# Performance work log

Measured on AMD Instinct MI355X. Metric: run time of the kernel, lower is better.

Reference implementation:

```python
"""Hybrid bidirectional encoder trunk, DEPTH layers, applied to two request groups with shared weights.

Inputs: x_prompt (BATCH, SEQ, D_MODEL), x_sample (DEC_BATCH, DEC_SEQ, D_MODEL), plus weights.
Outputs: (y_prompt (BATCH, SEQ, D_MODEL), y_sample (DEC_BATCH, DEC_SEQ, D_MODEL)).
Even layers: chunked gMLP spatial gating (A) || differential attention (B) as parallel head groups.
Odd layers: windowed grouped-query attention with learned sink logits (C).
Every layer is followed by a squared-ReLU MLP. Sandwich RMSNorm around every sub-layer.
"""
import math
import jax, jax.numpy as jnp
from jax import lax

D_MODEL = 2048
BATCH = 16
SEQ = 2048
DEPTH = 4
DEC_BATCH = 2
DEC_SEQ = 16384

HEAD_DIM = 128
CHUNK = 128
Q_BLOCK = 128
A_GROUPS = D_MODEL // (2 * HEAD_DIM)
A_WIDTH = A_GROUPS * HEAD_DIM
B_HEADS = D_MODEL // (2 * HEAD_DIM)
B_QK_DIM = HEAD_DIM // 2
B_V_DIM = HEAD_DIM
B_QK_WIDTH = 2 * B_HEADS * B_QK_DIM
B_WIDTH = B_HEADS * B_V_DIM
AB_IN = 2 * A_WIDTH + 2 * B_QK_WIDTH + B_WIDTH
AB_OUT = A_WIDTH + B_WIDTH
C_HEADS = D_MODEL // HEAD_DIM
C_KV_HEADS = 4
C_GROUP = C_HEADS // C_KV_HEADS
C_WINDOW = 128
C_IN = (C_HEADS + 2 * C_KV_HEADS) * HEAD_DIM
C_OUT = C_HEADS * HEAD_DIM
D_FF = 4 * D_MODEL
ROPE_THETA = 500000.0
ROPE_FRACTION = 4
N_AB_LAYERS = (DEPTH + 1) // 2
N_C_LAYERS = DEPTH // 2
EPS = 1e-6


def rms_norm(x, g):
    xf = x.astype(jnp.float32)
    y = xf * lax.rsqrt(jnp.mean(xf * xf, axis=-1, keepdims=True) + EPS)
    return (y * g.astype(jnp.float32)).astype(x.dtype)


def partial_rope(x, rot_dim):
    S = x.shape[1]
    half = rot_dim // 2
    inv = ROPE_THETA ** (-jnp.arange(half, dtype=jnp.float32) / half)
    ang = jnp.arange(S, dtype=jnp.float32)[:, None] * inv[None, :]
    cos = jnp.cos(ang)[None, :, None, :].astype(x.dtype)
    sin = jnp.sin(ang)[None, :, None, :].astype(x.dtype)
    x1, x2, rest = x[..., :half], x[..., half:rot_dim], x[..., rot_dim:]
    return jnp.concatenate([x1 * cos - x2 * sin, x2 * cos + x1 * sin, rest], axis=-1)


def chunked_gmlp(u, v, vnorm_g, ws, bs):
    B, S, G, C = v.shape
    u = jax.nn.gelu(u)
    v = rms_norm(jax.nn.gelu(v), vnorm_g)
    vc = v.reshape(B, S // CHUNK, CHUNK, G, C)
    mixed = jnp.einsum('gpq,bnqgc->bnpgc', ws, vc) + bs.T[:, :, None]
    return (u * mixed.reshape(B, S, G, C)).reshape(B, S, G * C)


def diff_attention(q, k, v, lam, lam_init, subnorm_g):
    B, S, _, H, dk = q.shape
    dv = v.shape[-1]
    nq = S // Q_BLOCK
    qb = q.reshape(B, nq, Q_BLOCK, 2, H, dk).transpose(1, 0, 2, 3, 4, 5)
    scale = dk ** -0.5

    def block(qblk):
        s = jnp.einsum('bqihd,bkihd->bihqk', qblk, k).astype(jnp.float32) * scale
        p = jax.nn.softmax(s, axis=-1)
        a = p[:, 0] - lam * p[:, 1]
        return jnp.einsum('bhqk,bkhd->bqhd', a.astype(v.dtype), v)

    o = lax.map(block, qb)
    o = o.transpose(1, 0, 2, 3, 4).reshape(B, S, H, dv)
    o = rms_norm(o, subnorm_g) * (1.0 - lam_init)
    return o.reshape(B, S, H * dv)


def window_gqa_sink(q, k, v, sink):
    B, S, HQ, d = q.shape
    nb = S // CHUNK
    qb = q.reshape(B, nb, CHUNK, C_KV_HEADS, C_GROUP, d)

    def band(t):
        tp = jnp.pad(t, ((0, 0), (CHUNK, CHUNK), (0, 0), (0, 0)))
        tp = tp.reshape(B, nb + 2, CHUNK, C_KV_HEADS, d)
        return jnp.concatenate([tp[:, :-2], tp[:, 1:-1], tp[:, 2:]], axis=2)

    kb, vb = band(k), band(v)
    s = jnp.einsum('bnqkgd,bnjkd->bnkgqj', qb, kb).astype(jnp.float32) * (d ** -0.5)
    qpos = jnp.arange(nb)[:, None, None] * CHUNK + jnp.arange(CHUNK)[None, :, None]
    kpos = (jnp.arange(nb)[:, None, None] - 1) * CHUNK + jnp.arange(3 * CHUNK)[None, None, :]
    valid = (jnp.abs(kpos - qpos) <= C_WINDOW) & (kpos >= 0) & (kpos < S)
    s = jnp.where(valid[None, :, None, None], s, -jnp.inf)
    sink_l = sink.astype(jnp.float32).reshape(C_KV_HEADS, C_GROUP)[None, None, :, :, None, None]
    m = jnp.maximum(jnp.max(s, axis=-1, keepdims=True), sink_l)
    p = jnp.exp(s - m)
    p = p / (jnp.sum(p, axis=-1, keepdims=True) + jnp.exp(sink_l - m))
    o = jnp.einsum('bnkgqj,bnjkd->bnqkgd', p.astype(v.dtype), vb)
    return o.reshape(B, S, HQ * d)


def ab_mixer(h, w_in, w_out, vnorm_g, ws, bs, lam_vecs, subnorm_g, lam_init):
    B, S, _ = h.shape
    z = h @ w_in
    u, va, qd, kd, vd = jnp.split(
        z, [A_WIDTH, 2 * A_WIDTH, 2 * A_WIDTH + B_QK_WIDTH, 2 * A_WIDTH + 2 * B_QK_WIDTH], axis=-1)
    a_out = chunked_gmlp(u.reshape(B, S, A_GROUPS, HEAD_DIM), va.reshape(B, S, A_GROUPS, HEAD_DIM),
                         vnorm_g, ws, bs)
    rot = B_QK_DIM // ROPE_FRACTION
    q = partial_rope(qd.reshape(B, S, 2 * B_HEADS, B_QK_DIM), rot).reshape(B, S, 2, B_HEADS, B_QK_DIM)
    k = partial_rope(kd.reshape(B, S, 2 * B_HEADS, B_QK_DIM), rot).reshape(B, S, 2, B_HEADS, B_QK_DIM)
    lv = lam_vecs.astype(jnp.float32)
    lam = jnp.exp(jnp.sum(lv[0] * lv[1])) - jnp.exp(jnp.sum(lv[2] * lv[3])) + lam_init
    b_out = diff_attention(q, k, vd.reshape(B, S, B_HEADS, B_V_DIM), lam, lam_init, subnorm_g)
    return jnp.concatenate([a_out, b_out], axis=-1) @ w_out


def c_mixer(h, w_in, w_out, sink):
    B, S, _ = h.shape
    z = h @ w_in
    qd, kd, vd = jnp.split(z, [C_HEADS * HEAD_DIM, (C_HEADS + C_KV_HEADS) * HEAD_DIM], axis=-1)
    rot = HEAD_DIM // ROPE_FRACTION
    q = partial_rope(qd.reshape(B, S, C_HEADS, HEAD_DIM), rot)
    k = partial_rope(kd.reshape(B, S, C_KV_HEADS, HEAD_DIM), rot)
    v = vd.reshape(B, S, C_KV_HEADS, HEAD_DIM)
    return window_gqa_sink(q, k, v, sink) @ w_out


def trunk(x, norm_mix_pre, norm_mix_post, norm_mlp_pre, norm_mlp_post,
          w_in_ab, w_out_ab, a_vnorm, a_ws, a_bs, b_lambda, b_subnorm,
          w_in_c, w_out_c, c_sink, w_up, w_down):
    for i in range(DEPTH):
        h = rms_norm(x, norm_mix_pre[i])
        j = i // 2
        if i % 2 == 0:
            lam_init = 0.8 - 0.6 * math.exp(-0.3 * i)
            h = ab_mixer(h, w_in_ab[j], w_out_ab[j], a_vnorm[j], a_ws[j], a_bs[j],
                         b_lambda[j], b_subnorm[j], lam_init)
        else:
            h = c_mixer(h, w_in_c[j], w_out_c[j], c_sink[j])
        x = x + rms_norm(h, norm_mix_post[i])
        h = rms_norm(x, norm_mlp_pre[i])
        h = jnp.square(jax.nn.relu(h @ w_up[i])) @ w_down[i]
        x = x + rms_norm(h, norm_mlp_post[i])
    return x


def setup_inputs(seed: int = 0) -> dict:
    key = jax.random.key(seed)
    ks = jax.random.split(key, 20)
    f32 = jnp.float32
    nrm = lambda k, shape, scale: jax.random.normal(k, shape, f32) * scale
    return {
        'x_prompt': nrm(ks[0], (BATCH, SEQ, D_MODEL), 1.0),
        'x_sample': nrm(ks[1], (DEC_BATCH, DEC_SEQ, D_MODEL), 1.0),
        'norm_mix_pre': 1.0 + nrm(ks[2], (DEPTH, D_MODEL), 0.05),
        'norm_mix_post': 1.0 + nrm(ks[3], (DEPTH, D_MODEL), 0.05),
        'norm_mlp_pre': 1.0 + nrm(ks[4], (DEPTH, D_MODEL), 0.05),
        'norm_mlp_post': 1.0 + nrm(ks[5], (DEPTH, D_MODEL), 0.05),
        'w_in_ab': nrm(ks[6], (N_AB_LAYERS, D_MODEL, AB_IN), D_MODEL ** -0.5),
        'w_out_ab': nrm(ks[7], (N_AB_LAYERS, AB_OUT, D_MODEL), AB_OUT ** -0.5),
        'a_vnorm': 1.0 + nrm(ks[8], (N_AB_LAYERS, A_GROUPS, HEAD_DIM), 0.05),
        'a_ws': nrm(ks[9], (N_AB_LAYERS, A_GROUPS, CHUNK, CHUNK), CHUNK ** -0.5),
        'a_bs': 1.0 + nrm(ks[10], (N_AB_LAYERS, A_GROUPS, CHUNK), 0.1),
        'b_lambda': nrm(ks[11], (N_AB_LAYERS, 4, B_QK_DIM), 0.1),
        'b_subnorm': 1.0 + nrm(ks[12], (N_AB_LAYERS, B_V_DIM), 0.05),
        'w_in_c': nrm(ks[13], (N_C_LAYERS, D_MODEL, C_IN), D_MODEL ** -0.5),
        'w_out_c': nrm(ks[14], (N_C_LAYERS, C_OUT, D_MODEL), C_OUT ** -0.5),
        'c_sink': nrm(ks[15], (N_C_LAYERS, C_HEADS), 0.5),
        'w_up': nrm(ks[16], (DEPTH, D_MODEL, D_FF), D_MODEL ** -0.5),
        'w_down': nrm(ks[17], (DEPTH, D_FF, D_MODEL), D_FF ** -0.5),
    }


def reference(x_prompt, x_sample, norm_mix_pre, norm_mix_post, norm_mlp_pre, norm_mlp_post,
              w_in_ab, w_out_ab, a_vnorm, a_ws, a_bs, b_lambda, b_subnorm,
              w_in_c, w_out_c, c_sink, w_up, w_down):
    y_prompt = trunk(x_prompt, norm_mix_pre, norm_mix_post, norm_mlp_pre, norm_mlp_post,
                     w_in_ab, w_out_ab, a_vnorm, a_ws, a_bs, b_lambda, b_subnorm,
                     w_in_c, w_out_c, c_sink, w_up, w_down)
    y_sample = trunk(x_sample, norm_mix_pre, norm_mix_post, norm_mlp_pre, norm_mlp_post,
                     w_in_ab, w_out_ab, a_vnorm, a_ws, a_bs, b_lambda, b_subnorm,
                     w_in_c, w_out_c, c_sink, w_up, w_down)
    return (y_prompt, y_sample)
```

## Files before the change

### kernel.hip

```cpp
#include <hip/hip_runtime.h>
#include <hip/hip_bf16.h>
#include <cstdio>
#include <cstdint>
#include <cmath>
__device__ __forceinline__ int opaque_tid(int wv) { int t = (wv << 6) | (int)__builtin_amdgcn_mbcnt_hi(~0u, __builtin_amdgcn_mbcnt_lo(~0u, 0u)); asm volatile("" : "+v"(t)); return t; }
__device__ __forceinline__ int xor32_addr() { int a = (int)((__builtin_amdgcn_mbcnt_hi(~0u, __builtin_amdgcn_mbcnt_lo(~0u, 0u)) ^ 32u) << 2); asm volatile("" : "+v"(a)); return a; }
template <int K> __device__ __forceinline__ float xor_get(float v) {
    if constexpr (K < 32) return __builtin_bit_cast(float, __builtin_amdgcn_ds_swizzle(__builtin_bit_cast(int, v), (K << 10) | 0x1f));
    else return __builtin_bit_cast(float, __builtin_amdgcn_ds_bpermute(xor32_addr(), __builtin_bit_cast(int, v)));
}
template <int K> __device__ __forceinline__ float xor_add(float v) { return v + xor_get<K>(v); }
namespace pg8 {
#define PG8_LAS __attribute__((address_space(3)))
typedef unsigned short bf16_t;
typedef short bf16x8 __attribute__((ext_vector_type(8)));
typedef float f32x4 __attribute__((ext_vector_type(4)));
typedef unsigned u32x4 __attribute__((ext_vector_type(4)));
constexpr int BM = 256, BK = 64, HALF = 128, HTB = HALF * BK * 2  , STAGE_BYTES = 8 * HTB, NXCD = 8, WGM = 4;

__host__ __device__ __forceinline__ int lds_byte(int r, int c) { const int st = (r >> 4) * 2 + (c >> 5), rr = r & 15, cc = c & 31, ob = rr * 64 + cc * 2; return st * 1024 + (ob ^ (((ob >> 9) & 1) << 5)); }
__host__ __device__ __forceinline__ void stage_rc(int b, int& R, int& C) { const int st = b / 1024, sb = b % 1024, swz = sb ^ (((sb >> 9) & 1) << 5); R = (st >> 1) * 16 + swz / 64; C = (st & 1) * 32 + (swz % 64) / 2; }
__host__ __device__ __forceinline__ int perm32(int rho) { const int n = rho >> 4, i = rho & 15; return 8 * (i >> 2) + 4 * n + (i & 3); }

struct Unit { int pm, pn; };
// ... 207 lines not shown
using f32x16 = __attribute__((ext_vector_type(16))) float;
using u32x4  = __attribute__((ext_vector_type(4))) unsigned;
constexpr int KVBLK = 64;
constexpr size_t SHM_V = KVBLK * 128 * 2, SHM_K = KVBLK * 128 * 2;
constexpr size_t SHM_SCR = 2 * SHM_V + 2 * SHM_K;
constexpr size_t SHM_ATTN = SHM_SCR + 8 * 64 * 4;
constexpr float THR = 8.f;
#define KSWZ(row, colB) ((row) * 256 + ((colB) ^ (((row) & 7) << 4)))
#define SBAR() __builtin_amdgcn_sched_barrier(0)
__device__ __forceinline__ int crow(int r, int hi) { return (r & 3) + 8 * (r >> 2) + 4 * hi; }
__device__ __forceinline__ unsigned cvtpk(float lo, float hi) { unsigned r; asm volatile("v_cvt_pk_bf16_f32 %0, %1, %2" : "=v"(r) : "v"(lo), "v"(hi)); return r; }
__device__ __forceinline__ float max3f(float a, float b, float c) { return __builtin_fmaxf(__builtin_fmaxf(a, b), c); }
__device__ __forceinline__ float bf2f(unsigned short b) { return __uint_as_float(((unsigned)b) << 16); }

constexpr float THRL = 8.f;
template <bool MASK, bool FIRST>
__device__ __forceinline__ void partialSM(f32x16& p0, f32x16& p1, float& mhat, f32x16& negm, float& alpha, int mb, int hi) {
  if (MASK) {
#pragma unroll
    for (int r = 0; r < 16; ++r) { const int d = mb + crow(r, hi) + 128;
      if ((unsigned)d > 256u) p0[r] = -INFINITY; if ((unsigned)(d + 32) > 256u) p1[r] = -INFINITY; }
  }
  float pmax;
  { float a = max3f(p0[0], p0[1], p1[0]), b = max3f(p0[2], p0[3], p1[1]); a = max3f(a, p1[2], p1[3]);
#pragma unroll
    for (int r = 4; r < 16; r += 4) { a = max3f(a, p0[r], p0[r + 1]); b = max3f(b, p0[r + 2], p0[r + 3]); a = max3f(a, p1[r], p1[r + 1]); b = max3f(b, p1[r + 2], p1[r + 3]); }
    pmax = fmaxf(a, b); }
  { float pmax2 = pmax; asm volatile("" : "+v"(pmax2));
    auto rr = __builtin_amdgcn_permlane32_swap(__float_as_uint(pmax), __float_as_uint(pmax2), false, false);
    pmax = fmaxf(__uint_as_float(rr[0]), __uint_as_float(rr[1])); }
  alpha = 1.f;
  if (FIRST || !__builtin_expect(__all(pmax <= THRL), 1)) {
    const float dl = FIRST ? pmax : fmaxf(pmax, 0.f);
    mhat += dl;
#pragma unroll
    for (int r = 0; r < 16; ++r) { p0[r] -= dl; p1[r] -= dl; }
#pragma unroll
    for (int r = 0; r < 16; ++r) negm[r] = -mhat;
    asm volatile("" : "+v"(negm));
    alpha = __builtin_amdgcn_exp2f(-dl);
  }
#pragma unroll
  for (int r = 0; r < 16; ++r) p0[r] = __builtin_amdgcn_exp2f(p0[r]);
}
__device__ __forceinline__ void finishSM(f32x16& p0, f32x16& p1, float alpha, float& l_reg, bf16x8& pa0, bf16x8& pa1, bf16x8& pa2, bf16x8& pa3) {
#pragma unroll
  for (int r = 0; r < 16; ++r) p1[r] = __builtin_amdgcn_exp2f(p1[r]);
  float ps = 0;
#pragma unroll
  for (int r = 0; r < 16; ++r) ps += p0[r];
#pragma unroll
  for (int r = 0; r < 16; ++r) ps += p1[r];
  { float ps2 = ps; asm volatile("" : "+v"(ps2));
    auto rr = __builtin_amdgcn_permlane32_swap(__float_as_uint(ps), __float_as_uint(ps2), false, false);
    ps = __uint_as_float(rr[0]) + __uint_as_float(rr[1]); }
  l_reg = l_reg * alpha + ps;
#define PK4(P, BASE, OUT) do { u32x4 w = {cvtpk(P[BASE + 0], P[BASE + 1]), cvtpk(P[BASE + 2], P[BASE + 3]), cvtpk(P[BASE + 4], P[BASE + 5]), cvtpk(P[BASE + 6], P[BASE + 7])}; \
    OUT = *reinterpret_cast<bf16x8*>(&w); } while (0)
  PK4(p0, 0, pa0); PK4(p0, 8, pa1); PK4(p1, 0, pa2); PK4(p1, 8, pa3);
#undef PK4
}
template <int ND0>
__device__ __forceinline__ void qkt(f32x16& p0, f32x16& p1, const char* Ks, const bf16x8* qr, const f32x16& negm, int r32, int hi, int kb0) {
#pragma unroll
  for (int d0 = 0; d0 < ND0; ++d0) { const int cb = ((kb0 + d0) * 16 + hi * 8) * 2;
    bf16x8 b0 = *reinterpret_cast<const bf16x8*>(Ks + KSWZ(r32, cb));
    bf16x8 b1 = *reinterpret_cast<const bf16x8*>(Ks + KSWZ(32 + r32, cb));
    if (d0 == 0) { p0 = __builtin_amdgcn_mfma_f32_32x32x16_bf16(b0, qr[0], negm, 0, 0, 0); p1 = __builtin_amdgcn_mfma_f32_32x32x16_bf16(b1, qr[0], negm, 0, 0, 0); }
    else { p0 = __builtin_amdgcn_mfma_f32_32x32x16_bf16(b0, qr[d0], p0, 0, 0, 0); p1 = __builtin_amdgcn_mfma_f32_32x32x16_bf16(b1, qr[d0], p1, 0, 0, 0); } }
}
__device__ __forceinline__ int v_st(int k, int c) { const int kk = k; return ((kk >> 3) * 4 + (c >> 5)) * 512 + ((kk & 7) * 32 + (c & 31)) * 2; }
__device__ __forceinline__ int v_rd_base(int lane) { return ((lane & 3) << 3) | (((lane >> 2) & 3) << 6) | (((lane >> 4) & 1) << 5) | (((lane >> 5) & 1) << 8); }
constexpr int v_rd_off(int d0, int ks, int half) { return d0 * 512 + ks * 4096 + half * 2048; }
template <int OFF> __device__ __forceinline__ s16x4 tr_read(int vb) {
  s16x4 r; asm volatile("ds_read_b64_tr_b16 %0, %1 offset:%2" : "=&v"(r) : "v"(vb), "i"(OFF) : "memory"); return r;
}
template <int D0> __device__ __forceinline__ void pv_one(f32x16& od, int vb, bf16x8 pa0, bf16x8 pa1, bf16x8 pa2, bf16x8 pa3) {
  const s16x4 l0 = tr_read<v_rd_off(D0, 0, 0)>(vb), h0 = tr_read<v_rd_off(D0, 0, 1)>(vb), l1 = tr_read<v_rd_off(D0, 1, 0)>(vb), h1 = tr_read<v_rd_off(D0, 1, 1)>(vb);
  const s16x4 l2 = tr_read<v_rd_off(D0, 2, 0)>(vb), h2 = tr_read<v_rd_off(D0, 2, 1)>(vb), l3 = tr_read<v_rd_off(D0, 3, 0)>(vb), h3 = tr_read<v_rd_off(D0, 3, 1)>(vb);
  asm volatile("s_waitcnt lgkmcnt(0)" ::: "memory"); SBAR();
#define PK(L, H) (bf16x8){L[0], L[1], L[2], L[3], H[0], H[1], H[2], H[3]}
  od = __builtin_amdgcn_mfma_f32_32x32x16_bf16(pa0, PK(l0, h0), od, 0, 0, 0);
  od = __builtin_amdgcn_mfma_f32_32x32x16_bf16(pa1, PK(l1, h1), od, 0, 0, 0);
  od = __builtin_amdgcn_mfma_f32_32x32x16_bf16(pa2, PK(l2, h2), od, 0, 0, 0);
  od = __builtin_amdgcn_mfma_f32_32x32x16_bf16(pa3, PK(l3, h3), od, 0, 0, 0);
#undef PK
}
__device__ __forceinline__ void pv_d0(f32x16* o, int vb, bf16x8 pa0, bf16x8 pa1, bf16x8 pa2, bf16x8 pa3) {
  pv_one<0>(o[0], vb, pa0, pa1, pa2, pa3); pv_one<1>(o[1], vb, pa0, pa1, pa2, pa3); pv_one<2>(o[2], vb, pa0, pa1, pa2, pa3); pv_one<3>(o[3], vb, pa0, pa1, pa2, pa3);
}

template <int ND0, bool MASK, int SDEPTH, bool FIRSTREF, bool SKIP>
__device__ __forceinline__ void attn_core(const bf16x8* qr, const bf16* __restrict__ Kt, const bf16* __restrict__ Vt, const long ld, const int NT, const int mb0, const int kb0,
                                          float mhat, float& l_reg, f32x16 (&o)[4], char* lds, const int wv) {
  const int tid = opaque_tid(wv), wid = tid >> 6, lane = tid & 63, r32 = lane & 31, hi = lane >> 5;
  char* V_lds = lds; char* K_lds = lds + 2 * SHM_V;
  float* al_l = (float*)(lds + SHM_SCR) + wid * 64 + 32;
  const int sr = tid >> 4, sc = (tid & 15) * 8, vst0 = v_st(sr, sc), vst1 = v_st(32 + sr, sc);
  const int vb0 = (int)(uintptr_t)V_lds + v_rd_base(lane);
  const int wrel = (MASK && SKIP) ? __builtin_amdgcn_readfirstlane(mb0 + r32) : 0;
#define ACT(t) (!(MASK && SKIP) || (unsigned)(wrel + 64 * (t) + 191) <= 350u)
  struct { bf16x8 vs0, vs1, ks0, ks1; } sr_[SDEPTH];
#define SLOAD(i, k0) do { sr_[i].vs0 = *(const bf16x8*)(Vt + (long)(k0) * ld); sr_[i].vs1 = *(const bf16x8*)(Vt + (long)((k0) + 32) * ld); \
    sr_[i].ks0 = *(const bf16x8*)(Kt + (long)(k0) * ld); sr_[i].ks1 = *(const bf16x8*)(Kt + (long)((k0) + 32) * ld); } while (0)
#define SWRITE(b, i) do { *(bf16x8*)(V_lds + (b) * SHM_V + vst0) = sr_[i].vs0; *(bf16x8*)(V_lds + (b) * SHM_V + vst1) = sr_[i].vs1; const int kc = sc * 2; \
    *(bf16x8*)(K_lds + (b) * SHM_K + KSWZ(sr, kc)) = sr_[i].ks0; *(bf16x8*)(K_lds + (b) * SHM_K + KSWZ(32 + sr, kc)) = sr_[i].ks1; } while (0)
#define SWAIT() do { if constexpr (SDEPTH == 2) asm volatile("s_waitcnt vmcnt(4)" ::: "memory"); else asm volatile("s_waitcnt vmcnt(0)" ::: "memory"); } while (0)
#define RESC(a) do { if (__any((a) < 1.f)) { if (hi == 0) al_l[r32] = (a); asm volatile("s_waitcnt lgkmcnt(0)" ::: "memory"); \
    _Pragma("unroll") for (int d = 0; d < 4; ++d) _Pragma("unroll") for (int r = 0; r < 16; ++r) o[d][r] *= al_l[crow(r, hi)]; } } while (0)
  f32x16 pA0, pA1, pB0, pB1; float alA = 1.f, alB = 1.f; bf16x8 pa0, pa1, pa2, pa3;
  f32x16 negm;
#pragma unroll
  for (int r = 0; r < 16; ++r) negm[r] = -mhat;
  asm volatile("" : "+v"(negm));
  constexpr int SE = 0, SO = SDEPTH - 1;
  bool aA = ACT(0), aB = false;
  SLOAD(SE, 0); asm volatile("s_waitcnt vmcnt(0)" ::: "memory"); SWRITE(0, SE); __syncthreads();
  if (aA) { qkt<ND0>(pA0, pA1, K_lds, qr, negm, r32, hi, kb0); partialSM<MASK, FIRSTREF>(pA0, pA1, mhat, negm, alA, mb0, hi); }
  SLOAD(SO, KVBLK); if constexpr (SDEPTH == 2) { if (2 < NT) SLOAD(SE, 2 * KVBLK); }
  SWAIT(); SWRITE(1, SO); __syncthreads();
  for (int j = 1; j + 1 < NT; j += 2) {
    aB = ACT(j);
    SBAR(); if (aB) qkt<ND0>(pB0, pB1, K_lds + SHM_K, qr, negm, r32, hi, kb0);
    if (aA) finishSM(pA0, pA1, alA, l_reg, pa0, pa1, pa2, pa3); SBAR();
    SLOAD(SO, (j + SDEPTH) * KVBLK); SBAR();
    if (aA) pv_d0(o, vb0, pa0, pa1, pa2, pa3);
    alB = 1.f; if (aB) partialSM<MASK, false>(pB0, pB1, mhat, negm, alB, mb0 + j * KVBLK, hi);
    __syncthreads(); SWAIT(); SWRITE(0, SE);
    RESC(alB); __syncthreads();
    aA = ACT(j + 1);
    SBAR(); if (aA) qkt<ND0>(pA0, pA1, K_lds, qr, negm, r32, hi, kb0);
    if (aB) finishSM(pB0, pB1, alB, l_reg, pa0, pa1, pa2, pa3); SBAR();
    if (SDEPTH == 1 || j + 3 < NT) SLOAD(SE, (j + 1 + SDEPTH) * KVBLK); SBAR();
    if (aB) pv_d0(o, vb0 + (int)SHM_V, pa0, pa1, pa2, pa3);
    alA = 1.f; if (aA) partialSM<MASK, false>(pA0, pA1, mhat, negm, alA, mb0 + (j + 1) * KVBLK, hi);
    __syncthreads(); SWAIT(); SWRITE(1, SO);
    RESC(alA); __syncthreads();
  }
  aB = ACT(NT - 1);
  SBAR(); if (aB) qkt<ND0>(pB0, pB1, K_lds + SHM_K, qr, negm, r32, hi, kb0);
  if (aA) finishSM(pA0, pA1, alA, l_reg, pa0, pa1, pa2, pa3); SBAR();
  if (aA) pv_d0(o, vb0, pa0, pa1, pa2, pa3);
  alB = 1.f; if (aB) partialSM<MASK, false>(pB0, pB1, mhat, negm, alB, mb0 + (NT - 1) * KVBLK, hi);
  __syncthreads(); RESC(alB);
  if (aB) { finishSM(pB0, pB1, alB, l_reg, pa0, pa1, pa2, pa3); SBAR();
    pv_d0(o, vb0 + (int)SHM_V, pa0, pa1, pa2, pa3); }
#undef ACT
#undef SLOAD
#undef SWRITE
#undef SWAIT
#undef RESC
}

constexpr size_t RING_SCR = 6 * 16384;
template <int ND0, bool MASK, bool FIRSTREF>
__device__ __forceinline__ void attn_core_ring(const bf16x8* qr, const char* __restrict__ zb, const unsigned offK, const unsigned offV, const long ld, const int NT, const int mb0, const int kb0,
                                               float mhat, float& l_reg, f32x16 (&o)[4], char* lds, const int wv) {
  const int tid = opaque_tid(wv), wid = tid >> 6, lane = tid & 63, r32 = lane & 31, hi = lane >> 5;
  char* V_lds = lds; char* K_lds = lds + 3 * 16384;
  float* al_l = (float*)(lds + RING_SCR) + wid * 64 + 32;
  const int sr = tid >> 4, sc = (tid & 15) * 8, vst0 = v_st(sr, sc), kst0 = KSWZ(sr, sc * 2);
  const int vb0 = (int)(uintptr_t)V_lds + v_rd_base(lane);
  bf16x8 svs0, svs1, sks0, sks1;
#define SLOAD(k0) do { const char* b0_ = zb + (long)(k0) * (ld * 2); const char* b1_ = b0_ + 32 * (ld * 2);                   \
    unsigned ov_ = offV, ok_ = offK; asm volatile("" : "+v"(ov_), "+v"(ok_));     \
    svs0 = *(const bf16x8*)(b0_ + ov_); svs1 = *(const bf16x8*)(b1_ + ov_); sks0 = *(const bf16x8*)(b0_ + ok_); sks1 = *(const bf16x8*)(b1_ + ok_); } while (0)
#define SWRITE(off) do { char* vw_ = V_lds + (off) + vst0; *(bf16x8*)vw_ = svs0; *(bf16x8*)(vw_ + 8192) = svs1;              \
    char* kw_ = K_lds + (off) + kst0; *(bf16x8*)kw_ = sks0; *(bf16x8*)(kw_ + 8192) = sks1; } while (0)
#define RESC(a) do { if (__any((a) < 1.f)) { if (hi == 0) al_l[r32] = (a); asm volatile("s_waitcnt lgkmcnt(0)" ::: "memory"); \
    _Pragma("unroll") for (int d = 0; d < 4; ++d) _Pragma("unroll") for (int r = 0; r < 16; ++r) o[d][r] *= al_l[crow(r, hi)]; } } while (0)
#define LBAR() asm volatile("s_waitcnt lgkmcnt(0)\n\ts_barrier" ::: "memory")
#define ROT() do { const int t_ = prv; prv = cur; cur = nxt; nxt = t_; } while (0)
  f32x16 pA0, pA1, pB0, pB1; float alA, alB; bf16x8 pa0, pa1, pa2, pa3;
  f32x16 negm;
#pragma unroll
  for (int r = 0; r < 16; ++r) negm[r] = -mhat;
  asm volatile("" : "+v"(negm));
  int prv = 2 * 16384, cur = 0, nxt = 16384;
  SLOAD(0); asm volatile("s_waitcnt vmcnt(0)" ::: "memory"); SWRITE(0); SLOAD(KVBLK);
  __syncthreads();
  qkt<ND0>(pA0, pA1, K_lds + cur, qr, negm, r32, hi, kb0);
  SWRITE(nxt); if (2 < NT) SLOAD(2 * KVBLK);
  partialSM<MASK, FIRSTREF>(pA0, pA1, mhat, negm, alA, mb0, hi);
  ROT();
  for (int j = 1; j + 1 < NT; j += 2) {
    LBAR();
    SBAR(); qkt<ND0>(pB0, pB1, K_lds + cur, qr, negm, r32, hi, kb0);
    SWRITE(nxt); if (j + 2 < NT) SLOAD((j + 2) * KVBLK); SBAR();
    finishSM(pA0, pA1, alA, l_reg, pa0, pa1, pa2, pa3); SBAR();
    pv_d0(o, vb0 + prv, pa0, pa1, pa2, pa3); partialSM<MASK, false>(pB0, pB1, mhat, negm, alB, mb0 + j * KVBLK, hi);
    RESC(alB); ROT();
    LBAR();
    SBAR(); qkt<ND0>(pA0, pA1, K_lds + cur, qr, negm, r32, hi, kb0);
    SWRITE(nxt); if (j + 3 < NT) SLOAD((j + 3) * KVBLK); SBAR();
    finishSM(pB0, pB1, alB, l_reg, pa0, pa1, pa2, pa3); SBAR();
    pv_d0(o, vb0 + prv, pa0, pa1, pa2, pa3); partialSM<MASK, false>(pA0, pA1, mhat, negm, alA, mb0 + (j + 1) * KVBLK, hi);
    RESC(alA); ROT();
  }
  LBAR();
  SBAR(); qkt<ND0>(pB0, pB1, K_lds + cur, qr, negm, r32, hi, kb0);
  finishSM(pA0, pA1, alA, l_reg, pa0, pa1, pa2, pa3); SBAR();
  pv_d0(o, vb0 + prv, pa0, pa1, pa2, pa3); partialSM<MASK, false>(pB0, pB1, mhat, negm, alB, mb0 + (NT - 1) * KVBLK, hi);
  RESC(alB);
  finishSM(pB0, pB1, alB, l_reg, pa0, pa1, pa2, pa3); SBAR();
  pv_d0(o, vb0 + cur, pa0, pa1, pa2, pa3);
  __syncthreads();
#undef SLOAD
#undef SWRITE
#undef RESC
#undef ROT
#undef LBAR
}
}
constexpr int DM = 2048, NTOK = 32768  , DEPTH = 4, AB_IN = 5120, C_INW = 3072, DFF = 8192;
constexpr float EPS = 1e-6f;
constexpr size_t MiB = 1u << 20;
constexpr size_t WS_CTL = 0, CTL_ZERO_BYTES = 1 * MiB;
constexpr size_t WS_TABB = 1 * MiB, WS_TABC = 2 * MiB, WS_MISC = 4 * MiB, WS_R2 = 5 * MiB;
constexpr size_t WS_WINAB = 8 * MiB, WS_WOUTAB = 48 * MiB, WS_WINC = 64 * MiB, WS_WOUTC = 88 * MiB, WS_WUP = 104 * MiB, WS_WDOWN = 232 * MiB;
constexpr size_t WS_H = 360 * MiB, WS_Z = 488 * MiB, WS_CAT = 808 * MiB, WS_HID = 488 * MiB, WS_OUT = 1000 * MiB, WS_END = 1128 * MiB;
static_assert(WS_WINAB + 2ull * AB_IN * DM * 2 <= WS_WOUTAB && WS_WOUTAB + 2ull * DM * DM * 2 <= WS_WINC && WS_WINC + 2ull * C_INW * DM * 2 <= WS_WOUTC && WS_WOUTC + 2ull * DM * DM * 2 <= WS_WUP &&
              WS_WUP + 4ull * DFF * DM * 2 <= WS_WDOWN && WS_WDOWN + 4ull * DFF * DM * 2 <= WS_H && WS_H + (size_t)NTOK * DM * 2 <= WS_Z && WS_Z + (size_t)NTOK * AB_IN * 2 <= WS_CAT &&
              WS_CAT + (size_t)NTOK * DM * 2 <= WS_OUT && WS_HID + (size_t)NTOK * DFF * 2 <= WS_OUT && WS_OUT + (size_t)NTOK * DM * 2 <= WS_END, "d_ws map");
constexpr int CW_BAR = 4096;
constexpr int NWAVES = 8;
constexpr int LDS_BYTES = 147456, RING_BYTES = 131072, MISC_OFF = RING_BYTES + 320;

#define GAS __attribute__((address_space(1)))
#define LAS __attribute__((address_space(3)))
typedef unsigned short bf16;
typedef unsigned v4u __attribute__((ext_vector_type(4)));
typedef unsigned v2u __attribute__((ext_vector_type(2)));
typedef float f32x4 __attribute__((ext_vector_type(4)));
typedef short bf16x8 __attribute__((ext_vector_type(8)));
typedef GAS unsigned gu32;
#define RLX_AGENT __ATOMIC_RELAXED, __HIP_MEMORY_SCOPE_AGENT
#define LDS_WAIT() asm volatile("s_waitcnt lgkmcnt(0)" ::: "memory")
__device__ __forceinline__ unsigned f2bf(float f) { unsigned u = __builtin_bit_cast(unsigned, f); return (u + 0x7fffu + ((u >> 16) & 1u)) >> 16; }
__device__ __forceinline__ unsigned pk2(float lo, float hi) { return f2bf(lo) | (f2bf(hi) << 16); }
__device__ __forceinline__ float bflo(unsigned w) { return __uint_as_float(w << 16); }
__device__ __forceinline__ float bfhi(unsigned w) { return __uint_as_float(w & 0xffff0000u); }

#define XB_TMO      128
#define XB_XCNT(j)  (256  + 64 * (j))
#define XB_XSUB(j)  (1280 + 64 * (j))
#define XB_XGEN(j)  (2304 + 64 * (j))
#define XB_TOP      3328
#define XB_TOPGEN   3392
#define XCD_BAR_WORDS 3456
#define XB_SPIN_CAP (1u << 18)

__device__ __forceinline__ unsigned xb_ld(unsigned* p)              { return __hip_atomic_load(p, __ATOMIC_RELAXED, __HIP_MEMORY_SCOPE_AGENT); }
__device__ __forceinline__ unsigned xb_add(unsigned* p, unsigned v) { return __hip_atomic_fetch_add(p, v, __ATOMIC_RELAXED, __HIP_MEMORY_SCOPE_AGENT); }
__device__ __forceinline__ unsigned xb_xcc_id() { return (unsigned)__builtin_amdgcn_s_getreg((3 << 11) | 20) & 0xFu; }
#define XB_SPIN(cond, bar) do { unsigned _sp = 0; while (cond) { __builtin_amdgcn_s_sleep(1); \
    if ((++_sp & 255u) == 0u) { if (xb_ld(&(bar)[XB_TMO])) break; if (_sp > XB_SPIN_CAP) { atomicAdd(&(bar)[XB_TMO], 1u); break; } } } } while (0)

struct XcdBarrier {
    unsigned* bar; unsigned x; unsigned wv;
    volatile LAS unsigned* st;
};

__device__ __forceinline__ XcdBarrier xcd_barrier_post(unsigned* bar, volatile LAS unsigned* st) {
    XcdBarrier b; b.bar = bar; b.x = xb_xcc_id(); b.st = st; b.wv = (unsigned)__builtin_amdgcn_readfirstlane(threadIdx.x >> 6);
    if (threadIdx.x == 0) (void)xb_add(&bar[XB_XCNT(b.x)], 1u);
    return b;
}
__device__ __forceinline__ void xcd_barrier_complete(unsigned* bar, unsigned x, unsigned& nloc, unsigned& nx) {
    const unsigned G = gridDim.x * gridDim.y * gridDim.z;
    unsigned sum, cnt, mine, sp = 0u;
    for (;;) {
        sum = 0u; cnt = 0u; mine = 0u;
#pragma unroll
        for (unsigned j = 0; j < 16; ++j) { const unsigned c = xb_ld(&bar[XB_XCNT(j)]); sum += c; cnt += (c > 0u) ? 1u : 0u; mine = (j == x) ? c : mine; }
        if (sum == G) break;
        __builtin_amdgcn_s_sleep(1);
        if ((++sp & 255u) == 0u) { if (xb_ld(&bar[XB_TMO])) break; if (sp > XB_SPIN_CAP) { atomicAdd(&bar[XB_TMO], 1u); break; } }
    }
    nloc = mine > 0u ? mine : 1u; nx = cnt > 0u ? cnt : 1u;
}

__device__ __forceinline__ void xcd_barrier(const XcdBarrier& b) {
    asm volatile("s_waitcnt vmcnt(0)" ::: "memory");
    __syncthreads();
    if (b.wv == 0u && __builtin_amdgcn_mbcnt_hi(~0u, __builtin_amdgcn_mbcnt_lo(~0u, 0u)) == 0u) {
        unsigned* bar = b.bar; unsigned bx = b.x; asm volatile("" : "+s"(bx));
        __builtin_amdgcn_s_waitcnt(0);
        unsigned nloc = b.st[0], nx = b.st[1];
        if (nloc == 0u) { xcd_barrier_complete(bar, bx, nloc, nx); b.st[0] = nloc; b.st[1] = nx; }
        const unsigned old = xb_add(&bar[XB_XSUB(bx)], 1u);
        const unsigned gen = old / nloc;
        if (old + 1u == (gen + 1u) * nloc) {
            __builtin_amdgcn_fence(__ATOMIC_RELEASE, "agent");
            asm volatile("s_waitcnt vmcnt(0)" ::: "memory");
            const unsigned og = xb_add(&bar[XB_TOP], 1u);
            const unsigned tg = og / nx;
            if (og + 1u == (tg + 1u) * nx) xb_add(&bar[XB_TOPGEN], 1u);
            else XB_SPIN(xb_ld(&bar[XB_TOPGEN]) == tg, bar);
            __builtin_amdgcn_fence(__ATOMIC_ACQUIRE, "agent");
            xb_add(&bar[XB_XGEN(bx)], 1u);
            asm volatile("s_waitcnt vmcnt(0)" ::: "memory");
        } else {
            XB_SPIN(xb_ld(&bar[XB_XGEN(bx)]) == gen, bar);
            __builtin_amdgcn_fence(__ATOMIC_ACQUIRE, "agent");
            asm volatile("s_waitcnt vmcnt(0)" ::: "memory");
        }
    }
    __syncthreads();
}
__device__ const double ROPE_INV[16] = { 1.0, 0.44036660267178046, 0.19392274474868576, 0.08539710028576561, 0.03760603093086393, 0.016560440080994446, 0.007292664737217109,
    0.003211445994752591, 0.001414213562373095, 0.000622772421914596, 0.0002742481756762073, 0.00012076973741146504, 5.318295896944988e-05, 2.341999896140934e-05,
    1.031338537721246e-05, 4.5416704806078695e-06 };
__device__ __forceinline__ void sincos_d(double a, float& s, float& c) {
    const double k = rint(a * 0.63661977236758134308);
    double y = fma(-k, 1.57079632679489655800e+00, a); y = fma(-k, 6.12323399573676603587e-17, y);
    const double y2 = y * y;
    double sp = -7.647163731819816e-13; sp = fma(sp, y2, 1.6059043836821613e-10); sp = fma(sp, y2, -2.505210838544172e-08); sp = fma(sp, y2, 2.7557319223985893e-06);
    sp = fma(sp, y2, -1.984126984126984e-04); sp = fma(sp, y2, 8.333333333333333e-03); sp = fma(sp, y2, -1.6666666666666666e-01); sp = fma(sp * y2, y, y);
    double cp = 4.779477332387385e-14; cp = fma(cp, y2, -1.1470745597729725e-11); cp = fma(cp, y2, 2.08767569878681e-09); cp = fma(cp, y2, -2.755731922398589e-07);
    cp = fma(cp, y2, 2.48015873015873e-05); cp = fma(cp, y2, -1.388888888888889e-03); cp = fma(cp, y2, 4.1666666666666664e-02); cp = fma(cp, y2, -0.5); cp = fma(cp, y2, 1.0);
    const int q = ((int)((long long)k)) & 3;
    const double ss = (q & 1) ? cp : sp, cc = (q & 1) ? sp : cp;
    s = (float)((q & 2) ? -ss : ss); c = (float)(((q + 1) & 2) ? -cc : cc);
}
__device__ __forceinline__ float wave_sum(float v) {
    v = xor_add<1>(v); v = xor_add<2>(v); v = xor_add<4>(v); v = xor_add<8>(v); v = xor_add<16>(v); v = xor_add<32>(v);
    return v;
}
__device__ __forceinline__ void p0_transpose_item(const float* W, int K, int N, bf16* WT, LAS float* scr, int item, int lane, const float* gk) {
    const int nblk = N / 32, kb = item / nblk, nb = item % nblk, k0 = 64 * kb, n0 = 32 * nb;
#pragma unroll 8
    for (int i = 0; i < 32; ++i) { const int kk = 2 * i + (lane >> 5); scr[kk * 33 + (lane & 31)] = W[(size_t)(k0 + kk) * N + n0 + (lane & 31)] * (gk ? gk[k0 + kk] : 1.f); }
    LDS_WAIT(); asm volatile("" ::: "memory");
    const int c = lane & 7;
#pragma unroll
    for (int j = 0; j < 4; ++j) { const int n = (lane >> 3) + 8 * j; const LAS float* s = scr + (8 * c) * 33 + n;
        v4u o; o.x = pk2(s[0 * 33], s[1 * 33]); o.y = pk2(s[2 * 33], s[3 * 33]); o.z = pk2(s[4 * 33], s[5 * 33]); o.w = pk2(s[6 * 33], s[7 * 33]);
        *(GAS v4u*)(WT + (size_t)(n0 + n) * K + k0 + 8 * c) = o; }
    LDS_WAIT(); asm volatile("" ::: "memory");
}

struct Args { const float* in[18]; float* out; unsigned char* ws; int ph_lo, ph_hi; };

__device__ __forceinline__ void prologue(const Args& a, LAS unsigned char* lds, int gw, int NGW, int lane, int wave) {
    unsigned char* ws = a.ws;
    LAS float* scr = (LAS float*)(lds + wave * 16384);
    constexpr int I0 = 32 * 160, I1 = 32 * 64, I2 = 32 * 96, I3 = 32 * 64, I4 = 32 * 256, I5 = 128 * 64;
    constexpr int NITEMS = 2 * I0 + 2 * I1 + 2 * I2 + 2 * I3 + 4 * I4 + 4 * I5;
    for (int it = gw; it < NITEMS; it += NGW) {
        int r = it;
        if (r < 2 * I0) { const int j = r / I0; p0_transpose_item(a.in[6] + (size_t)j * DM * AB_IN, DM, AB_IN, (bf16*)(ws + WS_WINAB) + (size_t)j * AB_IN * DM, scr, r % I0, lane, a.in[2] + (2 * j) * DM); continue; } r -= 2 * I0;
        if (r < 2 * I1) { const int j = r / I1; p0_transpose_item(a.in[7] + (size_t)j * DM * DM, DM, DM, (bf16*)(ws + WS_WOUTAB) + (size_t)j * DM * DM, scr, r % I1, lane, nullptr); continue; } r -= 2 * I1;
        if (r < 2 * I2) { const int j = r / I2; p0_transpose_item(a.in[13] + (size_t)j * DM * C_INW, DM, C_INW, (bf16*)(ws + WS_WINC) + (size_t)j * C_INW * DM, scr, r % I2, lane, a.in[2] + (2 * j + 1) * DM); continue; } r -= 2 * I2;
        if (r < 2 * I3) { const int j = r / I3; p0_transpose_item(a.in[14] + (size_t)j * DM * DM, DM, DM, (bf16*)(ws + WS_WOUTC) + (size_t)j * DM * DM, scr, r % I3, lane, nullptr); continue; } r -= 2 * I3;
        if (r < 4 * I4) { const int j = r / I4; p0_transpose_item(a.in[16] + (size_t)j * DM * DFF, DM, DFF, (bf16*)(ws + WS_WUP) + (size_t)j * DFF * DM, scr, r % I4, lane, a.in[4] + j * DM); continue; } r -= 4 * I4;
        { const int j = r / I5; p0_transpose_item(a.in[17] + (size_t)j * DFF * DM, DFF, DM, (bf16*)(ws + WS_WDOWN) + (size_t)j * DM * DFF, scr, r % I5, lane, nullptr); }
    }
// ... 378 lines not shown
```

Baseline: 28.18 ms.

## Use speculative fixed-max softmax with rare recompute fallback in ring attention

Replaces the per-tile online softmax (row max, rescale) in the ring attention loop with a speculative path. Exponentials are computed against the current running max, and the row-max reduction and rescale are skipped unless the tile's sum exceeds a threshold. When the threshold is exceeded, QK^T is recomputed, the max is raised and the exponentials are redone. This removes cross-lane max reductions and most rescales from the hot loop, at the cost of occasional recompute and a reliance on score statistics staying bounded.

```diff
diff --git a/kernel.hip b/kernel.hip
--- a/kernel.hip
+++ b/kernel.hip
@@ -383,6 +383,57 @@
 #undef RESC
 }
 
+__device__ __forceinline__ float rowmax_merged(const f32x16& p0, const f32x16& p1) {
+  float a = max3f(p0[0], p0[1], p1[0]), b = max3f(p0[2], p0[3], p1[1]); a = max3f(a, p1[2], p1[3]);
+#pragma unroll
+  for (int r = 4; r < 16; r += 4) { a = max3f(a, p0[r], p0[r + 1]); b = max3f(b, p0[r + 2], p0[r + 3]); a = max3f(a, p1[r], p1[r + 1]); b = max3f(b, p1[r + 2], p1[r + 3]); }
+  float pmax = fmaxf(a, b), pmax2 = pmax; asm volatile("" : "+v"(pmax2));
+  auto rr = __builtin_amdgcn_permlane32_swap(__float_as_uint(pmax), __float_as_uint(pmax2), false, false);
+  return fmaxf(__uint_as_float(rr[0]), __uint_as_float(rr[1]));
+}
+__device__ __forceinline__ float exp_sum(f32x16& p0, f32x16& p1, bool with_p0) {
+  if (with_p0) {
+#pragma unroll
+    for (int r = 0; r < 16; ++r) p0[r] = __builtin_amdgcn_exp2f(p0[r]);
+  }
+#pragma unroll
+  for (int r = 0; r < 16; ++r) p1[r] = __builtin_amdgcn_exp2f(p1[r]);
+  float ps = 0.f;
+#pragma unroll
+  for (int r = 0; r < 16; ++r) ps += p0[r];
+#pragma unroll
+  for (int r = 0; r < 16; ++r) ps += p1[r];
+  return ps;
+}
+template <int ND0>
+__device__ __forceinline__ void tailSM(f32x16& p0, f32x16& p1, float& mhat, f32x16& negm, float& alpha, float& ps, const char* Ks, const bf16x8* qr, int r32, int hi, int kb0) {
+  alpha = 1.f;
+  float s = exp_sum(p0, p1, true);
+  if (!__builtin_expect(__all(s <= 256.f), 1)) {
+    qkt<ND0>(p0, p1, Ks, qr, negm, r32, hi, kb0);
+    const float dl = fmaxf(rowmax_merged(p0, p1), 0.f);
+    mhat += dl;
+#pragma unroll
+    for (int r = 0; r < 16; ++r) { p0[r] -= dl; p1[r] -= dl; }
+#pragma unroll
+    for (int r = 0; r < 16; ++r) negm[r] = -mhat;
+    asm volatile("" : "+v"(negm));
+    alpha = __builtin_amdgcn_exp2f(-dl);
+    s = exp_sum(p0, p1, true);
+  }
+  ps = s;
+}
+__device__ __forceinline__ void finishP(const f32x16& p0, const f32x16& p1, float alpha, float ps, float& l_reg, bf16x8& pa0, bf16x8& pa1, bf16x8& pa2, bf16x8& pa3) {
+  { float ps2 = ps; asm volatile("" : "+v"(ps2));
+    auto rr = __builtin_amdgcn_permlane32_swap(__float_as_uint(ps), __float_as_uint(ps2), false, false);
+    ps = __uint_as_float(rr[0]) + __uint_as_float(rr[1]); }
+  l_reg = l_reg * alpha + ps;
+#define FP_PK4(P, BASE, OUT) do { u32x4 w = {cvtpk(P[BASE + 0], P[BASE + 1]), cvtpk(P[BASE + 2], P[BASE + 3]), cvtpk(P[BASE + 4], P[BASE + 5]), cvtpk(P[BASE + 6], P[BASE + 7])}; \
+    OUT = *reinterpret_cast<bf16x8*>(&w); } while (0)
+  FP_PK4(p0, 0, pa0); FP_PK4(p0, 8, pa1); FP_PK4(p1, 0, pa2); FP_PK4(p1, 8, pa3);
+#undef FP_PK4
+}
+
 constexpr size_t RING_SCR = 6 * 16384;
 template <int ND0, bool MASK, bool FIRSTREF>
 __device__ __forceinline__ void attn_core_ring(const bf16x8* qr, const char* __restrict__ zb, const unsigned offK, const unsigned offV, const long ld, const int NT, const int mb0, const int kb0,
@@ -402,7 +453,8 @@
     _Pragma("unroll") for (int d = 0; d < 4; ++d) _Pragma("unroll") for (int r = 0; r < 16; ++r) o[d][r] *= al_l[crow(r, hi)]; } } while (0)
 #define LBAR() asm volatile("s_waitcnt lgkmcnt(0)\n\ts_barrier" ::: "memory")
 #define ROT() do { const int t_ = prv; prv = cur; cur = nxt; nxt = t_; } while (0)
-  f32x16 pA0, pA1, pB0, pB1; float alA, alB; bf16x8 pa0, pa1, pa2, pa3;
+  static_assert(!MASK, "the ring body has no mask path");
+  f32x16 pA0, pA1, pB0, pB1; float alA, alB, psA, psB; bf16x8 pa0, pa1, pa2, pa3;
   f32x16 negm;
 #pragma unroll
   for (int r = 0; r < 16; ++r) negm[r] = -mhat;
@@ -413,27 +465,28 @@
   qkt<ND0>(pA0, pA1, K_lds + cur, qr, negm, r32, hi, kb0);
   SWRITE(nxt); if (2 < NT) SLOAD(2 * KVBLK);
   partialSM<MASK, FIRSTREF>(pA0, pA1, mhat, negm, alA, mb0, hi);
+  psA = exp_sum(pA0, pA1, false);
   ROT();
   for (int j = 1; j + 1 < NT; j += 2) {
     LBAR();
     SBAR(); qkt<ND0>(pB0, pB1, K_lds + cur, qr, negm, r32, hi, kb0);
     SWRITE(nxt); if (j + 2 < NT) SLOAD((j + 2) * KVBLK); SBAR();
-    finishSM(pA0, pA1, alA, l_reg, pa0, pa1, pa2, pa3); SBAR();
-    pv_d0(o, vb0 + prv, pa0, pa1, pa2, pa3); partialSM<MASK, false>(pB0, pB1, mhat, negm, alB, mb0 + j * KVBLK, hi);
+    finishP(pA0, pA1, alA, psA, l_reg, pa0, pa1, pa2, pa3); SBAR();
+    pv_d0(o, vb0 + prv, pa0, pa1, pa2, pa3); tailSM<ND0>(pB0, pB1, mhat, negm, alB, psB, K_lds + cur, qr, r32, hi, kb0);
     RESC(alB); ROT();
     LBAR();
     SBAR(); qkt<ND0>(pA0, pA1, K_lds + cur, qr, negm, r32, hi, kb0);
     SWRITE(nxt); if (j + 3 < NT) SLOAD((j + 3) * KVBLK); SBAR();
-    finishSM(pB0, pB1, alB, l_reg, pa0, pa1, pa2, pa3); SBAR();
-    pv_d0(o, vb0 + prv, pa0, pa1, pa2, pa3); partialSM<MASK, false>(pA0, pA1, mhat, negm, alA, mb0 + (j + 1) * KVBLK, hi);
+    finishP(pB0, pB1, alB, psB, l_reg, pa0, pa1, pa2, pa3); SBAR();
+    pv_d0(o, vb0 + prv, pa0, pa1, pa2, pa3); tailSM<ND0>(pA0, pA1, mhat, negm, alA, psA, K_lds + cur, qr, r32, hi, kb0);
     RESC(alA); ROT();
   }
   LBAR();
   SBAR(); qkt<ND0>(pB0, pB1, K_lds + cur, qr, negm, r32, hi, kb0);
-  finishSM(pA0, pA1, alA, l_reg, pa0, pa1, pa2, pa3); SBAR();
-  pv_d0(o, vb0 + prv, pa0, pa1, pa2, pa3); partialSM<MASK, false>(pB0, pB1, mhat, negm, alB, mb0 + (NT - 1) * KVBLK, hi);
+  finishP(pA0, pA1, alA, psA, l_reg, pa0, pa1, pa2, pa3); SBAR();
+  pv_d0(o, vb0 + prv, pa0, pa1, pa2, pa3); tailSM<ND0>(pB0, pB1, mhat, negm, alB, psB, K_lds + cur, qr, r32, hi, kb0);
   RESC(alB);
-  finishSM(pB0, pB1, alB, l_reg, pa0, pa1, pa2, pa3); SBAR();
+  finishP(pB0, pB1, alB, psB, l_reg, pa0, pa1, pa2, pa3); SBAR();
   pv_d0(o, vb0 + cur, pa0, pa1, pa2, pa3);
   __syncthreads();
 #undef SLOAD
```

After: 27.94 ms, median of 2. No clear change (-0.9%).
